# Optimization experiments

Measured on AMD Instinct MI355X. Metric: run time of the kernel, lower is better.

## Reference

```python
import numpy as np
import jax
import jax.numpy as jnp
from jax import lax

D_MODEL = 1024
BATCH = 4
SEQ = 8192
DEPTH = 1

HEAD_DIM = 64
NSA_HEADS = 8
NSA_KV_HEADS = 2
NSA_GROUP = NSA_HEADS // NSA_KV_HEADS
MOBA_HEADS = 8
D_NSA = NSA_HEADS * HEAD_DIM
D_NSA_KV = NSA_KV_HEADS * HEAD_DIM
D_MOBA = MOBA_HEADS * HEAD_DIM
D_MIX = D_NSA + D_MOBA
N_NSA_BRANCHES = 3
ROPE_THETA = 500000.0
ROPE_DIM = HEAD_DIM // 4
CMP_BLOCK = 32
CMP_STRIDE = 16
CMP_HIDDEN = 4 * HEAD_DIM
SEL_BLOCK = 64
SEL_TOPK = 16
WINDOW = 512
NSA_Q_CHUNK = 64
MOBA_BLOCK = 256
MOBA_TOPK = 3
MOBA_Q_CHUNK = 32
LN_EPS = 1e-5
DEEPNORM_ALPHA = (2.0 * DEPTH) ** 0.25
DEEPNORM_BETA = (8.0 * DEPTH) ** -0.25
NEG_BIG = -1e30
POS_BIG = 1e30

PROJ_SIZES = (D_NSA, D_NSA_KV, D_NSA_KV, D_NSA_KV, D_NSA_KV, D_NSA_KV, D_NSA_KV,
              N_NSA_BRANCHES * NSA_HEADS, D_NSA, D_MOBA, D_MOBA, D_MOBA, D_MOBA)
VALUE_SLOTS = (2, 4, 6, 11)
D_PROJ = sum(PROJ_SIZES)
PROJ_OFFSETS = tuple(int(o) for o in np.cumsum(PROJ_SIZES)[:-1])


def rope_tables(T):
    inv_freq = ROPE_THETA ** (-jnp.arange(0, ROPE_DIM, 2, dtype=jnp.float32) / ROPE_DIM)
    ang = jnp.arange(T, dtype=jnp.float32)[:, None] * inv_freq[None, :]
    return jnp.cos(ang), jnp.sin(ang)


def partial_rope(x, cos, sin):
    half = ROPE_DIM // 2
    xr = x[..., :ROPE_DIM].astype(jnp.float32)
    x1, x2 = xr[..., :half], xr[..., half:]
    c = cos[None, :, None, :]
    s = sin[None, :, None, :]
    rot = jnp.concatenate([x1 * c - x2 * s, x2 * c + x1 * s], axis=-1).astype(x.dtype)
    return jnp.concatenate([rot, x[..., ROPE_DIM:]], axis=-1)


def masked_softmax(s, mask):
    s = jnp.where(mask, s.astype(jnp.float32), NEG_BIG)
    m = jnp.max(s, axis=-1, keepdims=True)
    e = jnp.where(mask, jnp.exp(s - m), 0.0)
    d = jnp.sum(e, axis=-1, keepdims=True)
    return e / jnp.where(d > 0, d, 1.0)


def layer_norm(h, gain, bias):
    hf = h.astype(jnp.float32)
    mu = jnp.mean(hf, axis=-1, keepdims=True)
    var = jnp.mean(jnp.square(hf - mu), axis=-1, keepdims=True)
    y = (hf - mu) * lax.rsqrt(var + LN_EPS) * gain.astype(jnp.float32) + bias.astype(jnp.float32)
    return y.astype(h.dtype)


def gather_blocks(blocks, idx):
    return jax.vmap(jax.vmap(lambda bl, ix: bl[ix]))(blocks, idx)


def compress(kv, pos, w1, b1, w2):
    B, T, G, d = kv.shape
    n_per = CMP_BLOCK // CMP_STRIDE
    nc0 = T // CMP_STRIDE
    nc = nc0 - n_per + 1
    ch = kv.reshape(B, nc0, CMP_STRIDE, G, d)
    blocks = jnp.concatenate([ch[:, i:i + nc] for i in range(n_per)], axis=2)
    blocks = blocks + pos[None, None, :, None, :]
    flat = blocks.transpose(0, 3, 1, 2, 4).reshape(B, G, nc, CMP_BLOCK * d)
    return jax.nn.silu(flat @ w1 + b1) @ w2


def nsa_attention(q, k_cmp, v_cmp, k_slc, v_slc, k_win, v_win, gate_logits,
                  cmp_pos_k, cmp_w1_k, cmp_b1_k, cmp_w2_k,
                  cmp_pos_v, cmp_w1_v, cmp_b1_v, cmp_w2_v, cos, sin):
    B, T = q.shape[0], q.shape[1]
    G, R, d = NSA_KV_HEADS, NSA_GROUP, HEAD_DIM
    scale = d ** -0.5

    def to_groups(a):
        return a.reshape(B, T, G, R, d).transpose(0, 2, 3, 1, 4)

    q_raw = to_groups(q)
    q_rot = to_groups(partial_rope(q, cos, sin))

    kc = compress(k_cmp, cmp_pos_k, cmp_w1_k, cmp_b1_k, cmp_w2_k)
    vc = compress(v_cmp, cmp_pos_v, cmp_w1_v, cmp_b1_v, cmp_w2_v)
    nc = kc.shape[2]
    ns = T // SEL_BLOCK
    ks = partial_rope(k_slc, cos, sin).transpose(0, 2, 1, 3).reshape(B, G, ns, SEL_BLOCK, d)
    vs = v_slc.transpose(0, 2, 1, 3).reshape(B, G, ns, SEL_BLOCK, d)
    pad = ((0, 0), (0, 0), (WINDOW, 0), (0, 0))
    kw = jnp.pad(partial_rope(k_win, cos, sin).transpose(0, 2, 1, 3), pad)
    vw = jnp.pad(v_win.transpose(0, 2, 1, 3), pad)
    gates = jax.nn.sigmoid(gate_logits.astype(jnp.float32)).reshape(B, T, G, R, N_NSA_BRANCHES)
    gates = gates.transpose(0, 2, 3, 1, 4)

    c_start = jnp.arange(nc)[:, None] * CMP_STRIDE
    s_start = jnp.arange(ns)[None, :] * SEL_BLOCK
    overlap = ((c_start < s_start + SEL_BLOCK) & (c_start + CMP_BLOCK > s_start)).astype(jnp.float32)
    cmp_end = jnp.arange(nc) * CMP_STRIDE + CMP_BLOCK - 1
    n_sel = min(SEL_TOPK, ns)
    Qc = NSA_Q_CHUNK
    blk_ids = jnp.arange(ns)

    def chunk(c):
        s0 = c * Qc
        t = s0 + jnp.arange(Qc)
        qr = lax.dynamic_slice_in_dim(q_rot, s0, Qc, axis=3)
        qn = lax.dynamic_slice_in_dim(q_raw, s0, Qc, axis=3)
        g = lax.dynamic_slice_in_dim(gates, s0, Qc, axis=3)

        sc = jnp.einsum('bghqd,bgcd->bghqc', qn, kc) * scale
        pc = masked_softmax(sc, cmp_end[None, :] <= t[:, None])
        o_cmp = jnp.einsum('bghqc,bgcd->bghqd', pc.astype(vc.dtype), vc)

        imp = jnp.einsum('bghqc,cs->bgqs', pc, overlap)
        qblk = (t // SEL_BLOCK)[:, None]
        forced = (blk_ids[None, :] == 0) | (blk_ids[None, :] == qblk) | (blk_ids[None, :] == qblk - 1)
        imp = jnp.where(forced, POS_BIG, jnp.where(blk_ids[None, :] > qblk, NEG_BIG, imp))
        _, idx = lax.top_k(imp, n_sel)
        gk = gather_blocks(ks, idx)
        gv = gather_blocks(vs, idx)
        kpos = idx[..., None] * SEL_BLOCK + jnp.arange(SEL_BLOCK)
        ms = (kpos <= t[None, None, :, None, None]).reshape(B, G, 1, Qc, n_sel * SEL_BLOCK)
        ss = jnp.einsum('bghqd,bgqnld->bghqnl', qr, gk) * scale
        ps = masked_softmax(ss.reshape(B, G, R, Qc, n_sel * SEL_BLOCK), ms)
        ps = ps.reshape(ss.shape).astype(gv.dtype)
        o_slc = jnp.einsum('bghqnl,bgqnld->bghqd', ps, gv)

        kwin = lax.dynamic_slice_in_dim(kw, s0, Qc + WINDOW, axis=2)
        vwin = lax.dynamic_slice_in_dim(vw, s0, Qc + WINDOW, axis=2)
        kpos_w = (s0 - WINDOW + jnp.arange(Qc + WINDOW))[None, :]
        mw = (kpos_w <= t[:, None]) & (kpos_w > t[:, None] - WINDOW) & (kpos_w >= 0)
        sw = jnp.einsum('bghqd,bgkd->bghqk', qr, kwin) * scale
        pw = masked_softmax(sw, mw).astype(vwin.dtype)
        o_win = jnp.einsum('bghqk,bgkd->bghqd', pw, vwin)

        o = g[..., 0:1] * o_cmp + g[..., 1:2] * o_slc + g[..., 2:3] * o_win
        return o.astype(q.dtype)

    out = lax.map(chunk, jnp.arange(T // Qc))
    return out.transpose(1, 0, 4, 2, 3, 5).reshape(B, T, D_NSA)


def moba_attention(q, k, v, cos, sin):
    B, T = q.shape[0], q.shape[1]
    H, d, MB = MOBA_HEADS, HEAD_DIM, MOBA_BLOCK
    scale = d ** -0.5
    nb = max(-(-T // MB), 2)
    Tp = nb * MB
    pad = ((0, 0), (0, Tp - T), (0, 0), (0, 0))
    qp = jnp.pad(partial_rope(q, cos, sin), pad).transpose(0, 2, 1, 3)
    kp = jnp.pad(partial_rope(k, cos, sin), pad).transpose(0, 2, 1, 3)
    vp = jnp.pad(v, pad).transpose(0, 2, 1, 3)
    kb = kp.reshape(B, H, nb, MB, d)
    vb = vp.reshape(B, H, nb, MB, d)
    kmean = jnp.mean(kb.astype(jnp.float32), axis=3)
    k_top = min(MOBA_TOPK, nb - 1)
    Qc = MOBA_Q_CHUNK
    blk_ids = jnp.arange(nb)

    def chunk(c):
        s0 = c * Qc
        own = s0 // MB
        t = s0 + jnp.arange(Qc)
        qc = lax.dynamic_slice_in_dim(qp, s0, Qc, axis=2)
        sg = jnp.einsum('bhqd,bhnd->bhqn', qc.astype(jnp.float32), kmean)
        sg = jnp.where(blk_ids < own, sg, NEG_BIG)
        _, idx = lax.top_k(sg, k_top)
        valid = idx < own
        gk = gather_blocks(kb, idx)
        gv = gather_blocks(vb, idx)
        sp = jnp.einsum('bhqd,bhqnld->bhqnl', qc, gk).reshape(B, H, Qc, k_top * MB)
        mp = jnp.broadcast_to(valid[..., None], (B, H, Qc, k_top, MB)).reshape(B, H, Qc, k_top * MB)
        ko = lax.dynamic_slice_in_dim(kp, own * MB, MB, axis=2)
        vo = lax.dynamic_slice_in_dim(vp, own * MB, MB, axis=2)
        so = jnp.einsum('bhqd,bhld->bhql', qc, ko)
        mo = jnp.broadcast_to((own * MB + jnp.arange(MB))[None, :] <= t[:, None], so.shape)
        s = jnp.concatenate([sp, so], axis=-1) * scale
        m = jnp.concatenate([mp, mo], axis=-1)
        p = masked_softmax(s, m).astype(v.dtype)
        pp = p[..., :k_top * MB].reshape(B, H, Qc, k_top, MB)
        o = jnp.einsum('bhqnl,bhqnld->bhqd', pp, gv) + jnp.einsum('bhql,bhld->bhqd', p[..., k_top * MB:], vo)
        return o.astype(q.dtype)

    out = lax.map(chunk, jnp.arange(Tp // Qc))
    return out.transpose(1, 0, 3, 2, 4).reshape(B, Tp, D_MOBA)[:, :T]


def hybrid_layer(x, w_in, cmp_pos_k, cmp_w1_k, cmp_b1_k, cmp_w2_k,
                 cmp_pos_v, cmp_w1_v, cmp_b1_v, cmp_w2_v, w_out, ln_gain, ln_bias, cos, sin):
    B, T, _ = x.shape
    proj = x @ w_in
    (nsa_q, nsa_kc, nsa_vc, nsa_ks, nsa_vs, nsa_kw, nsa_vw, nsa_g, nsa_z,
     moba_q, moba_k, moba_v, moba_z) = jnp.split(proj, list(PROJ_OFFSETS), axis=-1)

    def heads(a, h):
        return a.reshape(B, T, h, HEAD_DIM)

    y_nsa = nsa_attention(heads(nsa_q, NSA_HEADS),
                          heads(nsa_kc, NSA_KV_HEADS), heads(nsa_vc, NSA_KV_HEADS),
                          heads(nsa_ks, NSA_KV_HEADS), heads(nsa_vs, NSA_KV_HEADS),
                          heads(nsa_kw, NSA_KV_HEADS), heads(nsa_vw, NSA_KV_HEADS),
                          nsa_g, cmp_pos_k, cmp_w1_k, cmp_b1_k, cmp_w2_k,
                          cmp_pos_v, cmp_w1_v, cmp_b1_v, cmp_w2_v, cos, sin)
    y_moba = moba_attention(heads(moba_q, MOBA_HEADS), heads(moba_k, MOBA_HEADS),
                            heads(moba_v, MOBA_HEADS), cos, sin)
    y = jnp.concatenate([y_nsa * jax.nn.silu(nsa_z), y_moba * jax.nn.silu(moba_z)], axis=-1)
    sub = y @ w_out
    return layer_norm(DEEPNORM_ALPHA * x + sub, ln_gain, ln_bias)


def setup_inputs(seed: int = 0) -> dict:
    key = jax.random.key(seed)
    ks = jax.random.split(key, 13)
    f32 = jnp.float32
    col_scale = np.ones((D_PROJ,), np.float32)
    starts = (0,) + PROJ_OFFSETS
    for slot in VALUE_SLOTS:
# ... rest of the reference not shown
```

## Files before the change

### kernel.hip

```cpp
#include <hip/hip_runtime.h>
#include <hip/hip_cooperative_groups.h>
#include <cstdio>
#include <cstdint>
namespace cg = cooperative_groups;
#define DI __device__ __forceinline__
namespace pg8 {
#define PG8_LAS __attribute__((address_space(3)))
typedef unsigned short bf16_t;
typedef short bf16x8 __attribute__((ext_vector_type(8)));
typedef float f32x4 __attribute__((ext_vector_type(4)));
typedef unsigned u32x4 __attribute__((ext_vector_type(4)));
constexpr int BM = 256, BK = 64, HALF = 128, HTB = HALF * BK * 2  , STAGE_BYTES = 8 * HTB, NXCD = 8, WGM = 8;

__host__ __device__ __forceinline__ int lds_byte(int r, int c) { const int st = (r >> 4) * 2 + (c >> 5), rr = r & 15, cc = c & 31, ob = rr * 64 + cc * 2; return st * 1024 + (ob ^ (((ob >> 9) & 1) << 5)); }
__host__ __device__ __forceinline__ void stage_rc(int b, int& R, int& C) { const int st = b / 1024, sb = b % 1024, swz = sb ^ (((sb >> 9) & 1) << 5); R = (st >> 1) * 16 + swz / 64; C = (st & 1) * 32 + (swz % 64) / 2; }
__host__ __device__ __forceinline__ int perm32(int rho) { const int n = rho >> 4, i = rho & 15; return 8 * (i >> 2) + 4 * n + (i & 3); }

struct Unit { int pm, pn; };
struct Gemm { const bf16_t* A; const bf16_t* Bt; int M, N, K; };

struct StaticOrder {
    int nM, nN, nwg, G, c;
    __host__ __device__ void init(int M, int N, int G_, int c_) { nM = M / BM; nN = N / BM; nwg = nM * nN; G = G_; c = c_; }
    __host__ __device__ bool next(int i, Unit& u) const {
// ... 258 lines not shown
}
DI void pv_tile(f32x16 (&o)[2], lcptr Vs, const f32x16& p0, const f32x16& p1, int lane, int hi) {
    lcptr vb = Vs + ((lane >> 4) & 1) * 32 + (lane & 3) * 8 + (4 * hi + ((lane & 15) >> 2)) * 64;
    bf16x8 pf[4]; pf[0] = pack8(p0, 0); pf[1] = pack8(p0, 8); pf[2] = pack8(p1, 0); pf[3] = pack8(p1, 8);
#pragma unroll
    for (int dh = 0; dh < 2; ++dh)
#pragma unroll
        for (int ks = 0; ks < 4; ++ks) {
            const s16x4 lo = vtr(vb + dh * 4096 + ks * 1024), hh = vtr(vb + dh * 4096 + ks * 1024 + 512);
            const bf16x8 vf = (bf16x8){lo[0], lo[1], lo[2], lo[3], hh[0], hh[1], hh[2], hh[3]};
            o[dh] = MFMA32(vf, pf[ks], o[dh]);
        }
}
DI float mask_scale(f32x16& p0, f32x16& p1, int klo, int khi, int hi) {
    const bool full = (klo <= 0) && (khi >= 63), none = (khi < klo) || (khi < 0) || (klo > 63);
    float mx;
    if (__all(full || none)) {
        const float bias = full ? 0.f : -INFINITY;
        float a = fmaxf(p0[0], p1[0]);
#pragma unroll
        for (int r = 1; r < 16; ++r) a = fmaxf(a, fmaxf(p0[r], p1[r]));
#pragma unroll
        for (int r = 0; r < 16; ++r) { p0[r] = p0[r] * L2E + bias; p1[r] = p1[r] * L2E + bias; }
        mx = a * L2E + bias;
    } else {
        const int lo2 = klo - 4 * hi, hi2 = khi - 4 * hi;
        float a = -INFINITY;
#pragma unroll
        for (int r = 0; r < 16; ++r) { const int kc = (r & 3) + 8 * (r >> 2);
            p0[r] = (kc >= lo2 && kc <= hi2) ? p0[r] * L2E : -INFINITY; p1[r] = (kc + 32 >= lo2 && kc + 32 <= hi2) ? p1[r] * L2E : -INFINITY; a = fmaxf(a, fmaxf(p0[r], p1[r])); }
        mx = a;
    }
    return fmaxf(mx, xhalf(mx));
}
DI void tile_online(lcptr slot, const bf16x8 (&qr)[4], int klo, int khi, float& m, float& l, f32x16 (&o)[2], int lane, int r32, int hi) {
    { const bool none = (khi < klo) || (khi < 0) || (klo > 63); if (__all(none)) return; }
    f32x16 p0, p1; qk_tile(p0, p1, slot, qr, r32, hi);
    const float mt = mask_scale(p0, p1, klo, khi, hi);
    const float mn = fmaxf(m, mt), alpha = __builtin_amdgcn_exp2f(m - mn); m = mn;
    float s = 0.f;
#pragma unroll
    for (int r = 0; r < 16; ++r) { p0[r] = __builtin_amdgcn_exp2f(p0[r] - mn); p1[r] = __builtin_amdgcn_exp2f(p1[r] - mn); s += p0[r] + p1[r]; }
    l = l * alpha + s;
#pragma unroll
    for (int r = 0; r < 16; ++r) { o[0][r] *= alpha; o[1][r] *= alpha; }
    pv_tile(o, slot + 8192, p0, p1, lane, hi);
}
constexpr float THR = 4.0f;
DI float max3f(float a, float b, float c) { return __builtin_fmaxf(__builtin_fmaxf(a, b), c); }
DI void tile_online2(lcptr slot, const bf16x8 (&qr)[4], int klo, int khi, float& mneg, bool& has, float& l, f32x16 (&o)[2], int lane, int r32, int hi) {
    const bool full = (klo <= 0) && (khi >= 63), none = (khi < klo) || (khi < 0) || (klo > 63);
    if (__all(none)) return;
    f32x16 p0, p1;
    { const float cinit = none ? -INFINITY : mneg;
#pragma unroll
      for (int r = 0; r < 16; ++r) { p0[r] = cinit; p1[r] = cinit; }
      lcptr kb = slot + hi * 1024 + r32 * 16;
#pragma unroll
      for (int d0 = 0; d0 < 4; ++d0) {
          const bf16x8 b0 = *(const LAS bf16x8*)(kb + d0 * 2048), b1 = *(const LAS bf16x8*)(kb + d0 * 2048 + 512);
          p0 = MFMA32(b0, qr[d0], p0); p1 = MFMA32(b1, qr[d0], p1);
      } }
    if (!__all(full || none)) {
        const int lo2 = klo - 4 * hi, hi2 = khi - 4 * hi;
#pragma unroll
        for (int r = 0; r < 16; ++r) { const int kc = (r & 3) + 8 * (r >> 2);
            p0[r] = (kc >= lo2 && kc <= hi2) ? p0[r] : -INFINITY; p1[r] = (kc + 32 >= lo2 && kc + 32 <= hi2) ? p1[r] : -INFINITY; }
    }
    float rm;
    { float a = max3f(p0[0], p0[1], p1[0]), b = max3f(p0[2], p0[3], p1[1]); a = max3f(a, p1[2], p1[3]);
#pragma unroll
      for (int r = 4; r < 16; r += 4) { a = max3f(a, p0[r], p0[r + 1]); b = max3f(b, p0[r + 2], p0[r + 3]); a = max3f(a, p1[r], p1[r + 1]); b = max3f(b, p1[r + 2], p1[r + 3]); }
      rm = fmaxf(a, b); rm = fmaxf(rm, xhalf(rm)); }
    const bool trig = has ? (rm > THR) : (rm > -INFINITY);
    if (__any(trig)) {
        const float dl = trig ? rm : 0.f;
        const float f = has ? __builtin_amdgcn_exp2f(-dl) : 1.0f;
        mneg -= dl; has = has || trig;
#pragma unroll
        for (int r = 0; r < 16; ++r) { p0[r] -= dl; p1[r] -= dl; }
        l *= f;
#pragma unroll
        for (int r = 0; r < 16; ++r) { o[0][r] *= f; o[1][r] *= f; }
    }
    float s0 = 0.f, s1 = 0.f;
#pragma unroll
    for (int r = 0; r < 16; ++r) { p0[r] = __builtin_amdgcn_exp2f(p0[r]); p1[r] = __builtin_amdgcn_exp2f(p1[r]); s0 += p0[r]; s1 += p1[r]; }
    l += s0 + s1;
    pv_tile(o, slot + 8192, p0, p1, lane, hi);
}
DI void tile_stats(lcptr slot, const bf16x8 (&qr)[4], int klo, int khi, float& m, float& l, int r32, int hi) {
    f32x16 p0, p1; qk_tile(p0, p1, slot, qr, r32, hi);
    const float mt = mask_scale(p0, p1, klo, khi, hi);
    const float mn = fmaxf(m, mt), alpha = __builtin_amdgcn_exp2f(m - mn); m = mn;
    float s = 0.f;
#pragma unroll
    for (int r = 0; r < 16; ++r) s += __builtin_amdgcn_exp2f(p0[r] - mn) + __builtin_amdgcn_exp2f(p1[r] - mn);
    l = l * alpha + s;
}
DI void tile_final(lcptr slot, const bf16x8 (&qr)[4], int klo, int khi, float m, float inv, f32x16 (&o)[2], float& carry, LAS float* imp_row  , bool writer, int lane, int r32, int hi) {
    f32x16 p0, p1; qk_tile(p0, p1, slot, qr, r32, hi);
    (void)mask_scale(p0, p1, klo, khi, hi);
#pragma unroll
    for (int r = 0; r < 16; ++r) { p0[r] = __builtin_amdgcn_exp2f(p0[r] - m) * inv; p1[r] = __builtin_amdgcn_exp2f(p1[r] - m) * inv; }
    float y3[8];
#pragma unroll
    for (int x = 0; x < 4; ++x) { y3[x] = xhalf(p0[4 * x + 3]); y3[4 + x] = xhalf(p1[4 * x + 3]); }
#pragma unroll
    for (int x = 0; x < 8; ++x) {
        const float bs = (x < 4) ? (p0[4 * x] + p0[4 * x + 1]) + (p0[4 * x + 2] + p0[4 * x + 3]) : (p1[4 * (x - 4)] + p1[4 * (x - 4) + 1]) + (p1[4 * (x - 4) + 2] + p1[4 * (x - 4) + 3]);
        const float prev = (x == 0) ? carry : y3[x == 0 ? 0 : x - 1];
        float v = bs + (hi ? y3[x] : prev);
        v += __shfl_xor(v, 1); v += __shfl_xor(v, 2);
        if (writer) imp_row[2 * x + hi] = v;
    }
    carry = y3[7];
    pv_tile(o, slot + 8192, p0, p1, lane, hi);
}
struct AP {
    unsigned char* ws;
#define AP_PTR(name, T_, off) DI T_* name() const { return (T_*)(ws + (off)); }
    AP_PTR(QN, const bf16_t, 80ull << 20) AP_PTR(QR, const bf16_t, 112ull << 20) AP_PTR(KCC, const bf16_t, (2ull << 20) + 256 * 1024) AP_PTR(VCC, const bf16_t, (2ull << 20) + 768 * 1024)
    AP_PTR(KS, const bf16_t, 160ull << 20) AP_PTR(VS, const bf16_t, 168ull << 20) AP_PTR(KW, const bf16_t, 176ull << 20) AP_PTR(VW, const bf16_t, 184ull << 20)
    AP_PTR(ZS, const bf16_t, 192ull << 20) AP_PTR(MQ, const bf16_t, 256ull << 20) AP_PTR(MK, const bf16_t, 288ull << 20) AP_PTR(MV, const bf16_t, 320ull << 20)
    AP_PTR(GT, const float, 352ull << 20) AP_PTR(KM, const float, 2ull << 20) AP_PTR(Y, bf16_t, 16ull << 20)
#undef AP_PTR
};
#define TILE_LOOP(NT, KPTR_EXPR, VPTR_EXPR, NEEDV, BOUNDS_STMT, COMPUTE_STMT) \
  { u32x4 kr_ = {0u, 0u, 0u, 0u}, vr_ = {0u, 0u, 0u, 0u}; \
    { const int i = 0; (void)i; stage_load(KPTR_EXPR, VPTR_EXPR, wid, lane, kr_, vr_, NEEDV); } \
    stage_write(lds, wid, lane, kr_, vr_, NEEDV); __syncthreads(); \
    const int nt_ = (NT); \
    for (int i_ = 0; i_ < nt_; ++i_) { \
      const bool more_ = i_ + 1 < nt_; \
      if (more_) { const int i = i_ + 1; (void)i; stage_load(KPTR_EXPR, VPTR_EXPR, wid, lane, kr_, vr_, NEEDV); } \
      { const int i = i_; (void)i; lcptr slot = lds + (i_ & 1) * 16384; int klo, khi; BOUNDS_STMT; COMPUTE_STMT; } \
      if (more_) stage_write(lds + ((i_ + 1) & 1) * 16384, wid, lane, kr_, vr_, NEEDV); \
      __syncthreads(); } }
DI void zero2(f32x16 (&o)[2]) {
#pragma unroll
    for (int r = 0; r < 16; ++r) { o[0][r] = 0.f; o[1][r] = 0.f; }
}
DI void load_q(bf16x8 (&qr)[4], const bf16_t* qrow, int hi) {
#pragma unroll
    for (int d0 = 0; d0 < 4; ++d0) qr[d0] = *(const bf16x8*)(qrow + 16 * d0 + 8 * hi);
}
DI float bf_lo(unsigned w) { return __uint_as_float(w << 16); }
DI float bf_hi(unsigned w) { return __uint_as_float(w & 0xffff0000u); }
DI void write_y(const f32x16 (&o)[2], float scale, const bf16_t* zrow, bf16_t* yrow, int hi) {
#pragma unroll
    for (int dh = 0; dh < 2; ++dh)
#pragma unroll
        for (int gq = 0; gq < 4; ++gq) {
            const int d = 32 * dh + 8 * gq + 4 * hi;
            const u32x2 z = *(const u32x2*)(zrow + d);
            u32x2 w; w.x = pg8::cvtpk(o[dh][4 * gq] * scale * bf_lo(z.x), o[dh][4 * gq + 1] * scale * bf_hi(z.x)); w.y = pg8::cvtpk(o[dh][4 * gq + 2] * scale * bf_lo(z.y), o[dh][4 * gq + 3] * scale * bf_hi(z.y));
            *(u32x2*)(yrow + d) = w;
        }
}
DI void nsa_item(const AP& P, lptr lds, int b, int g, int c, int wid, int lane) {
    const int r32 = lane & 31, hi = lane >> 5, qi = r32 >> 2, hh = r32 & 3, H = 4 * g + hh;
    const int tq = 64 * c + 8 * wid + qi;
    const size_t qoff = ((size_t)(b * 8 + H) * SEQ + tq) * 64;
    const size_t row = (size_t)b * SEQ + tq;
    bf16x8 qr[4]; load_q(qr, P.QN() + qoff, hi);
    const float* gp = P.GT() + row * 32 + H * 3; const float g0 = gp[0], g1 = gp[1], g2 = gp[2];
    f32x16 o[2];
    LAS float* otl = (LAS float*)(lds + 69632) + (wid * 64 + lane);
    const int ntok = (4 * c + 3) < 511 ? (4 * c + 3) : 511, ntc = (ntok + 63) >> 6;
    const bf16_t* kcc = P.KCC() + (size_t)(b * 2 + g) * 512 * 64; const bf16_t* vcc = P.VCC() + (size_t)(b * 2 + g) * 512 * 64;
    int khi_abs = (tq - 31) >> 4; khi_abs = khi_abs < 510 ? khi_abs : 510;
    float m = NEG_INIT, l = 0.f;
    TILE_LOOP(ntc, kcc + i * 4096, vcc + i * 4096, false, { klo = -64 * i; khi = khi_abs - 64 * i; }, tile_stats(slot, qr, klo, khi, m, l, r32, hi));
    l += xhalf(l);
    { const float inv = l > 0.f ? 1.0f / l : 0.f; float carry = 0.f; zero2(o);
      LAS float* imp = (LAS float*)(lds + 32768) + (8 * wid + qi) * 128;
      TILE_LOOP(ntc, kcc + i * 4096, vcc + i * 4096, true, { klo = -64 * i; khi = khi_abs - 64 * i; }, tile_final(slot, qr, klo, khi, m, inv, o, carry, imp + 16 * i, hh == 0, lane, r32, hi));
#pragma unroll
      for (int r = 0; r < 16; ++r) { otl[r * 512] = g0 * o[0][r]; otl[(16 + r) * 512] = g0 * o[1][r]; } }
    LAS unsigned* selb = (LAS unsigned*)(lds + 65536);
    for (int q2 = 0; q2 < 8; ++q2) {
        unsigned long long s0, s1;
        if (c <= 15) { s0 = (2ull << c) - 1ull; s1 = 0ull; }
        else {
            const LAS float* ir = (const LAS float*)(lds + 32768) + (8 * wid + q2) * 128;
            const float v0 = ir[lane], v1 = ir[64 + lane];
            const int nc2 = c - 2;
            const unsigned k0 = (lane >= 1 && lane <= nc2) ? __float_as_uint(v0) + 1u : 0u, k1 = (lane + 64 <= nc2) ? __float_as_uint(v1) + 1u : 0u;
            unsigned lo = 1u, hb = 0x7f800002u; unsigned long long m0 = 0ull, m1 = 0ull; bool exact = false;
            while (hb - lo > 1u) {
                const unsigned mid = lo + ((hb - lo) >> 1);
                m0 = __ballot(k0 >= mid); m1 = __ballot(k1 >= mid);
                const int cnt = __popcll(m0) + __popcll(m1);
                if (cnt == 13) { exact = true; break; }
                if (cnt > 13) lo = mid; else hb = mid;
            }
            if (!exact) {
                const unsigned long long gg0 = __ballot(k0 > lo), gg1 = __ballot(k1 > lo), e0 = __ballot(k0 == lo), e1 = __ballot(k1 == lo);
                const int need = 13 - __popcll(gg0) - __popcll(gg1);
                const unsigned long long lt = (1ull << lane) - 1ull;
                const int r0 = __popcll(e0 & lt), r1 = __popcll(e0) + __popcll(e1 & lt);
                m0 = gg0 | __ballot(k0 == lo && r0 < need); m1 = gg1 | __ballot(k1 == lo && r1 < need);
            }
            s0 = m0 | 1ull; s1 = m1;
            if (c - 1 < 64) s0 |= 1ull << (c - 1); else s1 |= 1ull << (c - 65);
            if (c < 64) s0 |= 1ull << c; else s1 |= 1ull << (c - 64);
        }
        if (lane == 0) { LAS unsigned* sp = selb + (8 * wid + q2) * 4; sp[0] = (unsigned)s0; sp[1] = (unsigned)(s0 >> 32); sp[2] = (unsigned)s1; sp[3] = (unsigned)(s1 >> 32); }
    }
    const unsigned sb0 = selb[(8 * wid + qi) * 4 + 0], sb1 = selb[(8 * wid + qi) * 4 + 1], sb2 = selb[(8 * wid + qi) * 4 + 2], sb3 = selb[(8 * wid + qi) * 4 + 3];
    load_q(qr, P.QR() + qoff, hi);
    const bf16_t* ks = P.KS() + (size_t)(b * 2 + g) * SEQ * 64; const bf16_t* vs = P.VS() + (size_t)(b * 2 + g) * SEQ * 64;
    float mneg = 0.f; bool has = false; l = 0.f; zero2(o);
    TILE_LOOP(c + 1, ks + (size_t)i * 4096, vs + (size_t)i * 4096, true,
              { klo = 0; const unsigned w = i < 32 ? sb0 : i < 64 ? sb1 : i < 96 ? sb2 : sb3; khi = (i == c) ? (tq - 64 * c) : (((w >> (i & 31)) & 1u) ? 63 : -1); },
              tile_online2(slot, qr, klo, khi, mneg, has, l, o, lane, r32, hi));
    l += xhalf(l);
    { const float f = l > 0.f ? g1 / l : 0.f;
#pragma unroll
      for (int r = 0; r < 16; ++r) { otl[r * 512] += f * o[0][r]; otl[(16 + r) * 512] += f * o[1][r]; } }
    const bf16_t* kw = P.KW() + (size_t)(b * 2 + g) * SEQ * 64; const bf16_t* vw = P.VW() + (size_t)(b * 2 + g) * SEQ * 64;
    const int j0 = c > 8 ? c - 8 : 0;
    mneg = 0.f; has = false; l = 0.f; zero2(o);
    TILE_LOOP(c - j0 + 1, kw + (size_t)(j0 + i) * 4096, vw + (size_t)(j0 + i) * 4096, true,
              { const int base = 64 * (j0 + i); klo = tq - 511 - base; khi = tq - base; },
              tile_online2(slot, qr, klo, khi, mneg, has, l, o, lane, r32, hi));
    l += xhalf(l);
    { const float f = l > 0.f ? g2 / l : 0.f;
#pragma unroll
      for (int r = 0; r < 16; ++r) { o[0][r] = otl[r * 512] + f * o[0][r]; o[1][r] = otl[(16 + r) * 512] + f * o[1][r]; } }
    write_y(o, 1.0f, P.ZS() + row * 1024 + H * 64, P.Y() + row * 1024 + H * 64, hi);
}
DI void moba_item(const AP& P, lptr lds, int b, int h, int own, int wid, int lane, int tid) {
    const int r32 = lane & 31, hi = lane >> 5;
    const int tq = 256 * own + 32 * wid + r32;
    const size_t hb = (size_t)(b * 8 + h) * SEQ * 64;
    const size_t row = (size_t)b * SEQ + tq;
    bf16x8 qr[4]; load_q(qr, P.MQ() + hb + (size_t)tq * 64, hi);
    unsigned bits = 0u;
    if (own <= 3) bits = (1u << own) - 1u;
    else {
        { const int j = tid >> 4, d4 = (tid & 15) * 4;
          const f32x4 km = *(const f32x4*)(P.KM() + ((size_t)(b * 8 + h) * 32 + j) * 64 + d4);
          const unsigned h01 = pg8::cvtpk(km[0], km[1]), h23 = pg8::cvtpk(km[2], km[3]);
          const unsigned l01 = pg8::cvtpk(km[0] - bf_lo(h01), km[1] - bf_hi(h01)), l23 = pg8::cvtpk(km[2] - bf_lo(h23), km[3] - bf_hi(h23));
          const int off = (d4 >> 3) * 1024 + j * 16 + (d4 & 7) * 2;
          *(LAS u32x2*)(lds + off) = (u32x2){h01, h23}; *(LAS u32x2*)(lds + 16384 + off) = (u32x2){l01, l23}; }
        __syncthreads();
        f32x16 sg;
#pragma unroll
        for (int r = 0; r < 16; ++r) sg[r] = 0.f;
        { lcptr kb = lds + hi * 1024 + r32 * 16;
#pragma unroll
          for (int d0 = 0; d0 < 4; ++d0) { const bf16x8 a = *(const LAS bf16x8*)(kb + d0 * 2048), a2 = *(const LAS bf16x8*)(kb + 16384 + d0 * 2048); sg = MFMA32(a, qr[d0], sg); sg = MFMA32(a2, qr[d0], sg); } }
#pragma unroll
        for (int r = 0; r < 16; ++r) if (crow(r, hi) >= own) sg[r] = -INFINITY;
#pragma unroll
        for (int rd = 0; rd < 3; ++rd) {
            float best = sg[0]; int bj = crow(0, hi);
#pragma unroll
            for (int r = 1; r < 16; ++r) if (sg[r] > best) { best = sg[r]; bj = crow(r, hi); }
            const float ob = xhalf(best); const int oj = __shfl_xor(bj, 32);
            if (ob > best || (ob == best && oj < bj)) { best = ob; bj = oj; }
            if (best > -INFINITY) bits |= 1u << bj;
#pragma unroll
            for (int r = 0; r < 16; ++r) if (crow(r, hi) == bj) sg[r] = -INFINITY;
        }
        __syncthreads();
    }
    const bf16_t* mk = P.MK() + hb; const bf16_t* mv = P.MV() + hb;
    float mneg = 0.f, l = 0.f; bool has = false; f32x16 o[2]; zero2(o);
    TILE_LOOP(4 * (own + 1), mk + (size_t)i * 4096, mv + (size_t)i * 4096, true,
              { const int j = i >> 2; klo = 0; khi = (j < own) ? (((bits >> j) & 1u) ? 63 : -1) : (tq - 64 * i); },
              tile_online2(slot, qr, klo, khi, mneg, has, l, o, lane, r32, hi));
    l += xhalf(l);
    write_y(o, l > 0.f ? 1.0f / l : 0.f, P.ZS() + row * 1024 + 512 + h * 64, P.Y() + row * 1024 + 512 + h * 64, hi);
}
}
using att::lptr; using att::lcptr;
using pg8::bf16_t; using pg8::bf16x8; using pg8::u32x4; using pg8::f32x4;
constexpr int NWAVES = 8, NTHREADS = 512;
constexpr int BATCH = 4, T = 8192, DM = 1024, M = BATCH * T;
constexpr int NPROJ = 4096;
constexpr float LN_EPS = 1e-5f;
constexpr size_t MiB = 1u << 20;
constexpr size_t WS_CTL = 0;
constexpr size_t WS_ROPE = 1 * MiB;
constexpr size_t WS_B1P = WS_ROPE + 512 * 1024;
constexpr size_t WS_KM = 2 * MiB;
constexpr size_t WS_KCC = WS_KM + 256 * 1024;
constexpr size_t WS_VCC = WS_KCC + 512 * 1024;
constexpr size_t WS_W2T = WS_VCC + 512 * 1024;
constexpr size_t WS_W1T = 4 * MiB;
constexpr size_t WS_WOT = 6 * MiB;
constexpr size_t WS_WT = 8 * MiB;
constexpr size_t WS_XB = 16 * MiB;
constexpr size_t WS_Y = WS_XB;
constexpr size_t WS_QN = 80 * MiB, WS_QR = 112 * MiB;
constexpr size_t WS_KC = 144 * MiB, WS_VC = 152 * MiB, WS_KS = 160 * MiB, WS_VS = 168 * MiB, WS_KW = 176 * MiB, WS_VW = 184 * MiB;
constexpr size_t WS_ZS = 192 * MiB;
constexpr size_t WS_MQ = 256 * MiB, WS_MK = 288 * MiB, WS_MV = 320 * MiB;
constexpr size_t WS_GT = 352 * MiB;
constexpr size_t WS_END = 356 * MiB;
constexpr int LDS_BYTES = 135168;

static_assert(WS_QN == (80ull << 20) && WS_QR == (112ull << 20) && WS_KCC == (2ull << 20) + 256 * 1024 && WS_VCC == (2ull << 20) + 768 * 1024 && WS_KS == (160ull << 20) && WS_VS == (168ull << 20) && WS_KW == (176ull << 20) && WS_VW == (184ull << 20) && WS_ZS == (192ull << 20) && WS_MQ == (256ull << 20) && WS_MK == (288ull << 20) && WS_MV == (320ull << 20) && WS_GT == (352ull << 20) && WS_KM == (2ull << 20) && WS_Y == (16ull << 20) && WS_KC == (144ull << 20) && WS_VC == (152ull << 20) && WS_ROPE == (1ull << 20), "AP / EpiProj offsets");
struct Args { const float* in[13]; float* out; unsigned char* ws; int ph_lo, ph_hi; };

DI unsigned pk2(float lo, float hi) { return pg8::cvtpk(lo, hi); }
template <class Map> DI void transpose_item(const float* W, int ldw, Map srccol, bf16_t* WT, int K, LAS float* scr, int kb, int nb, int lane) {
    const int k0 = 64 * kb, n0 = 32 * nb; const int sc = srccol(n0 + (lane & 31));
#pragma unroll 8
    for (int i = 0; i < 32; ++i) { const int kk = 2 * i + (lane >> 5); scr[kk * 33 + (lane & 31)] = sc >= 0 ? W[(size_t)(k0 + kk) * ldw + sc] : 0.f; }
    asm volatile("s_waitcnt lgkmcnt(0)" ::: "memory");
    const int c = lane & 7;
#pragma unroll
    for (int j = 0; j < 4; ++j) { const int n = (lane >> 3) + 8 * j; const LAS float* s = scr + (8 * c) * 33 + n;
        u32x4 o; o.x = pk2(s[0 * 33], s[1 * 33]); o.y = pk2(s[2 * 33], s[3 * 33]); o.z = pk2(s[4 * 33], s[5 * 33]); o.w = pk2(s[6 * 33], s[7 * 33]);
        *(u32x4*)(WT + (size_t)(n0 + n) * K + k0 + 8 * c) = o; }
    asm volatile("s_waitcnt lgkmcnt(0)" ::: "memory");
}
struct MapIdent { DI int operator()(int n) const { return n; } };
struct MapProj { DI int operator()(int n) const { return n < 1280 ? n : n < 3840 ? n + 24 : n < 3864 ? n - 2560 : -1; } };
DI float wave_sum(float v) {
#pragma unroll
    for (int o = 1; o < 64; o <<= 1) v += __shfl_xor(v, o);
    return v;
}
DI void sincos_d(double a, double& s, double& c) {
    const double q = __builtin_rint(a * 0.63661977236758134308);
    double r = __builtin_fma(-q, 1.57079632679489655800e+00, a); r = __builtin_fma(-q, 6.12323399573676603587e-17, r);
    const double r2 = r * r;
    double ps = -1.0 / 1307674368000.0; ps = ps * r2 + 1.0 / 6227020800.0; ps = ps * r2 - 1.0 / 39916800.0; ps = ps * r2 + 1.0 / 362880.0; ps = ps * r2 - 1.0 / 5040.0; ps = ps * r2 + 1.0 / 120.0; ps = ps * r2 - 1.0 / 6.0; ps = ps * r2 * r + r;
    double pc = 1.0 / 20922789888000.0; pc = pc * r2 - 1.0 / 87178291200.0; pc = pc * r2 + 1.0 / 479001600.0; pc = pc * r2 - 1.0 / 3628800.0; pc = pc * r2 + 1.0 / 40320.0; pc = pc * r2 - 1.0 / 720.0; pc = pc * r2 + 1.0 / 24.0; pc = pc * r2 - 0.5; pc = pc * r2 + 1.0;
    const int qi = (int)((long long)q & 3);
    s = (qi == 0) ? ps : (qi == 1) ? pc : (qi == 2) ? -ps : -pc;
    c = (qi == 0) ? pc : (qi == 1) ? -ps : (qi == 2) ? -pc : ps;
}
struct Frame { lptr lds; int tid, lane, wave, G, bx; };

DI void p0_prep(const Args& a, const Frame& F) {
    unsigned char* ws = a.ws;
    LAS float* scr = (LAS float*)(F.lds + F.wave * 16384);
    const int gw = F.bx * NWAVES + F.wave, NGW = F.G * NWAVES;
    if (F.bx == 0 && F.tid < 64) ((unsigned*)(ws + WS_CTL))[F.tid] = 0u;
    constexpr int I0 = 16 * 128, I1 = 16 * 32, I2 = 32 * 8, I3 = 4 * 2, I4 = 128;
    constexpr int NITEMS = I0 + I1 + 2 * I2 + 2 * I3 + I4;
    for (int it = gw; it < NITEMS; it += NGW) {
        int r = it;
        if (r < I0) { transpose_item(a.in[1], 3864, MapProj(), (bf16_t*)(ws + WS_WT), 1024, scr, r / 128, r % 128, F.lane); continue; } r -= I0;
        if (r < I1) { transpose_item(a.in[10], 1024, MapIdent(), (bf16_t*)(ws + WS_WOT), 1024, scr, r / 32, r % 32, F.lane); continue; } r -= I1;
        if (r < 2 * I2) { const int kv = r / I2; r %= I2; transpose_item(a.in[kv ? 7 : 3], 256, MapIdent(), (bf16_t*)(ws + WS_W1T) + (size_t)kv * 256 * 2048, 2048, scr, r / 8, r % 8, F.lane); continue; } r -= 2 * I2;
        if (r < 2 * I3) { const int kv = r / I3; r %= I3; transpose_item(a.in[kv ? 9 : 5], 64, MapIdent(), (bf16_t*)(ws + WS_W2T) + (size_t)kv * 64 * 256, 256, scr, r / 2, r % 2, F.lane); continue; } r -= 2 * I3;
        {
            float* pp = (float*)(ws + WS_B1P) + (size_t)r * 512;
#pragma unroll
            for (int e = 0; e < 8; ++e) { const int idx = e * 64 + F.lane, kv = idx >> 8, n = idx & 255; const float* pos = a.in[kv ? 6 : 2]; const float* w1 = a.in[kv ? 7 : 3];
                float s = 0.f;
#pragma unroll
                for (int k = 0; k < 16; ++k) s += pos[16 * r + k] * w1[(size_t)(16 * r + k) * 256 + n];
                pp[idx] = s; }
        }
    }
    { const f32x4* x4 = (const f32x4*)a.in[0]; u32x4* xb = (u32x4*)(ws + WS_XB); const size_t n8 = (size_t)M * DM / 8, stride = (size_t)F.G * NTHREADS;
      for (size_t i = (size_t)F.bx * NTHREADS + F.tid; i < n8; i += stride) { const f32x4 v0 = x4[2 * i], v1 = x4[2 * i + 1]; u32x4 o; o.x = pk2(v0[0], v0[1]); o.y = pk2(v0[2], v0[3]); o.z = pk2(v1[0], v1[1]); o.w = pk2(v1[2], v1[3]); xb[i] = o; } }
    { float* rp = (float*)(ws + WS_ROPE);
      for (int i = F.bx * NTHREADS + F.tid; i < T * 8; i += F.G * NTHREADS) { const int t = i >> 3, f = i & 7;
          const float invf = f == 0 ? 1.0f : f == 1 ? 0.19392274f : f == 2 ? 0.03760603f : f == 3 ? 0.0072926646f : f == 4 ? 0.0014142136f : f == 5 ? 0.0002742482f : f == 6 ? 5.318296e-05f : 1.0313386e-05f;
          const float ang = (float)t * invf; double s, c; sincos_d((double)ang, s, c);
          rp[t * 16 + f] = (float)c; rp[t * 16 + 8 + f] = (float)s; } }
}
DI void p2_compress_item(const Args& a, const Frame& F, int item) {
    unsigned char* ws = a.ws;
    const int kv = item >> 6, bg = (item >> 3) & 7, ib = item & 7;
    const bf16_t* src = (const bf16_t*)(ws + (kv ? WS_VC : WS_KC)) + (size_t)bg * T * 64;
    const bf16_t* w1t = (const bf16_t*)(ws + WS_W1T) + (size_t)kv * 256 * 2048;
    const bf16_t* w2t = (const bf16_t*)(ws + WS_W2T) + (size_t)kv * 64 * 256;
    bf16_t* dst = (bf16_t*)(ws + (kv ? WS_VCC : WS_KCC)) + (size_t)bg * 512 * 64;
    LAS float* b1p = (LAS float*)(F.lds);
    LAS float* red = (LAS float*)(F.lds + 1024);
    LAS bf16_t* Hs = (LAS bf16_t*)(F.lds + 4096);
    const int lane = F.lane, wid = F.wave, r32 = lane & 31, hi = lane >> 5;
    { const int n = F.tid & 255, half = F.tid >> 8; const float* pp = (const float*)(ws + WS_B1P) + kv * 256 + n; float s = 0.f;
      for (int j = 0; j < 64; ++j) s += pp[(size_t)(half * 64 + j) * 512];
      red[half * 256 + n] = s; }
    __syncthreads();
    if (F.tid < 256) b1p[F.tid] = red[F.tid] + red[256 + F.tid] + a.in[kv ? 8 : 4][F.tid];
    __syncthreads();
    att::f32x16 acc0, acc1;
#pragma unroll
    for (int r = 0; r < 16; ++r) { acc0[r] = 0.f; acc1[r] = 0.f; }
    { int i0 = 64 * ib + r32, i1 = i0 + 32; i0 = i0 < 510 ? i0 : 510; i1 = i1 < 510 ? i1 : 510;
      const bf16_t* a0p = src + (size_t)i0 * 16 * 64 + 8 * hi; const bf16_t* a1p = src + (size_t)i1 * 16 * 64 + 8 * hi; const bf16_t* bp = w1t + (size_t)(32 * wid + r32) * 2048 + 8 * hi;
#pragma unroll 4
      for (int s = 0; s < 128; ++s) { const bf16x8 fa0 = *(const bf16x8*)(a0p + 16 * s), fa1 = *(const bf16x8*)(a1p + 16 * s), fb = *(const bf16x8*)(bp + 16 * s);
          acc0 = MFMA32(fa0, fb, acc0); acc1 = MFMA32(fa1, fb, acc1); } }
    { const int n = 32 * wid + r32; const float bb = b1p[n];
#pragma unroll
      for (int r = 0; r < 16; ++r) { const int i = att::crow(r, hi);
          Hs[i * 264 + n] = (bf16_t)(pg8::cvtpk(pg8::silu_f(acc0[r] + bb), 0.f) & 0xffffu); Hs[(i + 32) * 264 + n] = (bf16_t)(pg8::cvtpk(pg8::silu_f(acc1[r] + bb), 0.f) & 0xffffu); } }
    __syncthreads();
    if (wid < 4) {
        const int rt = wid >> 1, ct = wid & 1; att::f32x16 acc2;
#pragma unroll
        for (int r = 0; r < 16; ++r) acc2[r] = 0.f;
#pragma unroll
        for (int s = 0; s < 16; ++s) { const bf16x8 fa = *(const LAS bf16x8*)(Hs + (32 * rt + r32) * 264 + 16 * s + 8 * hi), fb = *(const bf16x8*)(w2t + (size_t)(32 * ct + r32) * 256 + 16 * s + 8 * hi);
            acc2 = MFMA32(fa, fb, acc2); }
#pragma unroll
        for (int r = 0; r < 16; ++r) { const int i = 64 * ib + 32 * rt + att::crow(r, hi); dst[(size_t)i * 64 + 32 * ct + r32] = (bf16_t)(pg8::cvtpk(acc2[r], 0.f) & 0xffffu); }
    }
    __syncthreads();
}
DI void p2_kmean_item(const Args& a, const Frame& F, int item) {
    const bf16_t* mk = (const bf16_t*)(a.ws + WS_MK) + (size_t)item * 256 * 64;
    const int c = F.lane & 7, rg = F.lane >> 3; float s[8];
#pragma unroll
    for (int i = 0; i < 8; ++i) s[i] = 0.f;
#pragma unroll 4
    for (int p = 0; p < 32; ++p) { const u32x4 v = *(const u32x4*)(mk + (size_t)(8 * p + rg) * 64 + 8 * c);
        s[0] += att::bf_lo(v.x); s[1] += att::bf_hi(v.x); s[2] += att::bf_lo(v.y); s[3] += att::bf_hi(v.y); s[4] += att::bf_lo(v.z); s[5] += att::bf_hi(v.z); s[6] += att::bf_lo(v.w); s[7] += att::bf_hi(v.w); }
#pragma unroll
    for (int i = 0; i < 8; ++i) { s[i] += __shfl_xor(s[i], 8); s[i] += __shfl_xor(s[i], 16); s[i] += __shfl_xor(s[i], 32); }
    if (rg == 0) { float* o = (float*)(a.ws + WS_KM) + (size_t)item * 64 + 8 * c;
        *(f32x4*)o = (f32x4){s[0], s[1], s[2], s[3]} * (1.0f / 256.0f); *(f32x4*)(o + 4) = (f32x4){s[4], s[5], s[6], s[7]} * (1.0f / 256.0f); }
}
DI void p5_ln(const Args& a, const Frame& F) {
    const int gw = F.bx * NWAVES + F.wave, NGW = F.G * NWAVES;
    const f32x4* gn = (const f32x4*)a.in[11] + F.lane; const f32x4* bs = (const f32x4*)a.in[12] + F.lane;
    for (int r = gw; r < M; r += NGW) {
        f32x4* xr = (f32x4*)(a.out + (size_t)r * DM) + F.lane; f32x4 v[4]; float s = 0.f;
#pragma unroll
        for (int j = 0; j < 4; ++j) { v[j] = xr[64 * j]; s += (v[j][0] + v[j][1]) + (v[j][2] + v[j][3]); }
        const float mean = wave_sum(s) * (1.0f / DM); float s2 = 0.f;
#pragma unroll
        for (int j = 0; j < 4; ++j) { v[j] = v[j] - mean; s2 += (v[j][0] * v[j][0] + v[j][1] * v[j][1]) + (v[j][2] * v[j][2] + v[j][3] * v[j][3]); }
        const float rstd = 1.0f / sqrtf(wave_sum(s2) * (1.0f / DM) + LN_EPS);
#pragma unroll
        for (int j = 0; j < 4; ++j) xr[64 * j] = v[j] * rstd * gn[64 * j] + bs[64 * j];
    }
}
__global__ void __launch_bounds__(NTHREADS, 2) hymba_fwd(Args args) {
    extern __shared__ __attribute__((aligned(16))) unsigned char lds_raw[];
    cg::grid_group grid = cg::this_grid();
    Frame F; F.lds = (lptr)lds_raw; F.tid = threadIdx.x; F.lane = F.tid & 63; F.wave = __builtin_amdgcn_readfirstlane(F.tid >> 6); F.G = gridDim.x; F.bx = blockIdx.x;
    unsigned char* ws = args.ws;
    const int lo = args.ph_lo, hi = args.ph_hi;
#define IN(k) (lo <= (k) && (k) < hi)
#define SEAM(k) do { if (IN(k) && IN((k) + 1)) grid.sync(); } while (0)
#ifndef REPEAT_MASK
#define REPEAT_MASK 0
#endif
#define NREP(k) (((REPEAT_MASK) >> (k)) & 1 ? 2 : 1)
    for (int rep = 0; rep < NREP(0); ++rep) { if (rep) grid.sync();
#ifndef SKIP_P0
    if (IN(0)) { p0_prep(args, F); }
#endif
    }
    SEAM(0);
    for (int rep = 0; rep < NREP(1); ++rep) { if (rep) grid.sync();
#ifndef SKIP_P1
    if (IN(1)) {
        pg8::Gemm g{(const bf16_t*)(ws + WS_XB), (const bf16_t*)(ws + WS_WT), M, NPROJ, DM}; pg8::StaticOrder S; S.init(M, NPROJ, F.G, F.bx);
        pg8::EpiProj E{ws};
        pg8::gemm_phase<pg8::EpiProj, pg8::StaticOrder, true, true>((PG8_LAS unsigned char*)F.lds, g, S, E);
    }
#endif
    }
    SEAM(1);
    for (int rep = 0; rep < NREP(2); ++rep) { if (rep) grid.sync();
#ifndef SKIP_P2
    if (IN(2)) {
        for (int it = F.bx; it < 128; it += F.G) p2_compress_item(args, F, it);
        const int gw = ((F.bx + F.G - 128 % F.G) % F.G) * NWAVES + F.wave;
        for (int it = gw; it < 1024; it += F.G * NWAVES) p2_kmean_item(args, F, it);
    }
#endif
    }
    SEAM(2);
    for (int rep = 0; rep < NREP(3); ++rep) { if (rep) grid.sync();
#ifndef SKIP_P3
    if (IN(3)) {
        att::AP P{ws};
#ifdef PROBE_ZERO_Y
        { u32x4* yb = (u32x4*)(ws + WS_Y); const size_t n8 = (size_t)M * DM / 8; for (size_t i = (size_t)F.bx * NTHREADS + F.tid; i < n8; i += (size_t)F.G * NTHREADS) yb[i] = (u32x4){0u, 0u, 0u, 0u}; }
#else
        unsigned* qctr = (unsigned*)(ws + WS_CTL) + rep;
        LAS unsigned* qw = (LAS unsigned*)(F.lds + 66560);
        for (;;) {
            if (F.tid == 0) *qw = atomicAdd(qctr, 1u);
            __syncthreads();
            const unsigned n = *qw;
            __syncthreads();
            if (n >= 2048u) break;
            const unsigned k = n >> 1;
            if ((n & 1u) == 0u) { const int c = 127 - (int)(k >> 3), bg = (int)(k & 7);
#ifndef SKIP_NSA
 att::nsa_item(P, F.lds, bg >> 1, bg & 1, c, F.wave, F.lane);
#endif
 }
            else { const int own = 31 - (int)(k >> 5), bh = (int)(k & 31);
#ifndef SKIP_MOBA
 att::moba_item(P, F.lds, bh >> 3, bh & 7, own, F.wave, F.lane, F.tid);
#endif
 }
        }
#endif
    }
#endif
    }
    SEAM(3);
    for (int rep = 0; rep < NREP(4); ++rep) { if (rep) grid.sync();
#ifndef SKIP_P4
    if (IN(4)) {
        pg8::Gemm g{(const bf16_t*)(ws + WS_Y), (const bf16_t*)(ws + WS_WOT), M, DM, DM}; pg8::StaticOrder S; S.init(M, DM, F.G, F.bx);
        pg8::EpiOut E{args.in[0], args.out, 1.189207115002721f};
        pg8::gemm_phase<pg8::EpiOut, pg8::StaticOrder, true, true>((PG8_LAS unsigned char*)F.lds, g, S, E);
    }
#endif
    SEAM(4);
    if (IN(5)) p5_ln(args, F);
    }
#undef IN
#undef SEAM
}
#ifndef N_LAUNCHES
#define N_LAUNCHES 1
#endif
extern "C" void kernel_launch(void* const* d_in, const int* in_sizes, int n_in, void* d_out, int out_size, void* d_ws, size_t ws_size, hipStream_t stream) {
    static int grid = 0;
    if (grid == 0) {
        if (n_in != 13 || in_sizes[0] != M * DM || out_size != M * DM || ws_size < WS_END) { fprintf(stderr, "kernel_launch: unexpected shapes (n_in %d, in0 %d, out %d, ws %zu)\n", n_in, n_in > 0 ? in_sizes[0] : -1, out_size, ws_size); grid = -1; return; }
        int dev = 0, cus = 0, per_cu = 0;
        (void)hipGetDevice(&dev); (void)hipDeviceGetAttribute(&cus, hipDeviceAttributeMultiprocessorCount, dev);
        if (hipFuncSetAttribute((const void*)hymba_fwd, hipFuncAttributeMaxDynamicSharedMemorySize, LDS_BYTES) != hipSuccess) { fprintf(stderr, "kernel_launch: hipFuncSetAttribute failed\n"); grid = -1; return; }
        if (hipOccupancyMaxActiveBlocksPerMultiprocessor(&per_cu, (const void*)hymba_fwd, NTHREADS, LDS_BYTES) != hipSuccess || per_cu < 1) { fprintf(stderr, "kernel_launch: occupancy query failed (%d)\n", per_cu); (void)hipGetLastError(); per_cu = 1; }
        grid = cus * (per_cu < 1 ? 1 : 1);
    }
    if (grid < 0) return;
    Args a{};
    for (int i = 0; i < 13; ++i) a.in[i] = (const float*)d_in[i];
    a.out = (float*)d_out; a.ws = (unsigned char*)d_ws;
#if N_LAUNCHES == 1
    a.ph_lo = 0; a.ph_hi = 6;
    void* kargs[] = {&a};
    hipError_t e = hipLaunchCooperativeKernel((const void*)hymba_fwd, dim3(grid), dim3(NTHREADS), kargs, LDS_BYTES, stream);
    if (e != hipSuccess) fprintf(stderr, "cooperative launch failed: %s (grid %d)\n", hipGetErrorString(e), grid);
#else
    for (int p = 0; p < 6; ++p) { a.ph_lo = p; a.ph_hi = p + 1; hipLaunchKernelGGL(hymba_fwd, dim3(grid), dim3(NTHREADS), LDS_BYTES, stream, a); }
#endif
}
```

Measured before the change: 1.723 ms.

## Replace cooperative grid.sync with hierarchical per-XCD atomic barrier

Adds a two-level software grid barrier in global memory. Blocks first arrive on a per-XCD counter, then one leader per XCD arrives on a top-level counter, and release is signalled through generation words. Phase seams after phase 0 use this barrier instead of cooperative grid.sync, with the aim of cutting cross-die atomic traffic and barrier latency. The cost is more LDS and control-word state, spin loops with a timeout escape, and added risk in memory-ordering correctness.

```diff
diff --git a/kernel.hip b/kernel.hip
--- a/kernel.hip
+++ b/kernel.hip
@@ -584,7 +584,9 @@
 constexpr size_t WS_MQ = 256 * MiB, WS_MK = 288 * MiB, WS_MV = 320 * MiB;
 constexpr size_t WS_GT = 352 * MiB;
 constexpr size_t WS_END = 356 * MiB;
-constexpr int LDS_BYTES = 135168;
+constexpr int LDS_BYTES = 136192;
+constexpr int LDS_MISC = 135168;
+constexpr int CW_BAR = 1024;
 
 static_assert(WS_QN == (80ull << 20) && WS_QR == (112ull << 20) && WS_KCC == (2ull << 20) + 256 * 1024 && WS_VCC == (2ull << 20) + 768 * 1024 && WS_KS == (160ull << 20) && WS_VS == (168ull << 20) && WS_KW == (176ull << 20) && WS_VW == (184ull << 20) && WS_ZS == (192ull << 20) && WS_MQ == (256ull << 20) && WS_MK == (288ull << 20) && WS_MV == (320ull << 20) && WS_GT == (352ull << 20) && WS_KM == (2ull << 20) && WS_Y == (16ull << 20) && WS_KC == (144ull << 20) && WS_VC == (152ull << 20) && WS_ROPE == (1ull << 20), "AP / EpiProj offsets");
 struct Args { const float* in[13]; float* out; unsigned char* ws; int ph_lo, ph_hi; };
@@ -619,13 +621,81 @@
     s = (qi == 0) ? ps : (qi == 1) ? pc : (qi == 2) ? -ps : -pc;
     c = (qi == 0) ? pc : (qi == 1) ? -ps : (qi == 2) ? -pc : ps;
 }
+#define XB_TMO      128
+#define XB_XCNT(j)  (256  + 64 * (j))
+#define XB_XSUB(j)  (1280 + 64 * (j))
+#define XB_XGEN(j)  (2304 + 64 * (j))
+#define XB_TOP      3328
+#define XB_TOPGEN   3392
+#define XCD_BAR_WORDS 3456
+#define XB_SPIN_CAP (1u << 18)
+
+__device__ __forceinline__ unsigned xb_ld(unsigned* p)              { return __hip_atomic_load(p, __ATOMIC_RELAXED, __HIP_MEMORY_SCOPE_AGENT); }
+__device__ __forceinline__ unsigned xb_add(unsigned* p, unsigned v) { return __hip_atomic_fetch_add(p, v, __ATOMIC_RELAXED, __HIP_MEMORY_SCOPE_AGENT); }
+__device__ __forceinline__ unsigned xb_xcc_id() { return (unsigned)__builtin_amdgcn_s_getreg((3 << 11) | 20) & 0xFu; }
+#define XB_SPIN(cond, bar) do { unsigned _sp = 0; while (cond) { __builtin_amdgcn_s_sleep(1); \
+    if ((++_sp & 255u) == 0u) { if (xb_ld(&(bar)[XB_TMO])) break; if (_sp > XB_SPIN_CAP) { atomicAdd(&(bar)[XB_TMO], 1u); break; } } } } while (0)
+
+struct XcdBarrier {
+    unsigned* bar; unsigned x;
+    volatile LAS unsigned* st;
+};
+
+__device__ __forceinline__ XcdBarrier xcd_barrier_post(unsigned* bar, volatile LAS unsigned* st) {
+    XcdBarrier b; b.bar = bar; b.x = xb_xcc_id(); b.st = st;
+    if (threadIdx.x == 0) (void)xb_add(&bar[XB_XCNT(b.x)], 1u);
+    return b;
+}
+__device__ __forceinline__ void xcd_barrier_complete(unsigned* bar, unsigned x, unsigned& nloc, unsigned& nx) {
+    const unsigned G = gridDim.x * gridDim.y * gridDim.z;
+    unsigned sum, cnt, mine, sp = 0u;
+    for (;;) {
+        sum = 0u; cnt = 0u; mine = 0u;
+#pragma unroll
+        for (unsigned j = 0; j < 16; ++j) { const unsigned c = xb_ld(&bar[XB_XCNT(j)]); sum += c; cnt += (c > 0u) ? 1u : 0u; mine = (j == x) ? c : mine; }
+        if (sum == G) break;
+        __builtin_amdgcn_s_sleep(1);
+        if ((++sp & 255u) == 0u) { if (xb_ld(&bar[XB_TMO])) break; if (sp > XB_SPIN_CAP) { atomicAdd(&bar[XB_TMO], 1u); break; } }
+    }
+    nloc = mine > 0u ? mine : 1u; nx = cnt > 0u ? cnt : 1u;
+}
+
+__device__ __forceinline__ void xcd_barrier(const XcdBarrier& b) {
+    asm volatile("s_waitcnt vmcnt(0)" ::: "memory");
+    __syncthreads();
+    if (threadIdx.x == 0) {
+        unsigned* bar = b.bar;
+        __builtin_amdgcn_s_waitcnt(0);
+        unsigned nloc = b.st[0], nx = b.st[1];
+        if (nloc == 0u) { xcd_barrier_complete(bar, b.x, nloc, nx); b.st[0] = nloc; b.st[1] = nx; }
+        const unsigned old = xb_add(&bar[XB_XSUB(b.x)], 1u);
+        const unsigned gen = old / nloc;
+        if (old + 1u == (gen + 1u) * nloc) {
+            __builtin_amdgcn_fence(__ATOMIC_RELEASE, "agent");
+            asm volatile("s_waitcnt vmcnt(0)" ::: "memory");
+            const unsigned og = xb_add(&bar[XB_TOP], 1u);
+            const unsigned tg = og / nx;
+            if (og + 1u == (tg + 1u) * nx) xb_add(&bar[XB_TOPGEN], 1u);
+            else XB_SPIN(xb_ld(&bar[XB_TOPGEN]) == tg, bar);
+            __builtin_amdgcn_fence(__ATOMIC_ACQUIRE, "agent");
+            xb_add(&bar[XB_XGEN(b.x)], 1u);
+            asm volatile("s_waitcnt vmcnt(0)" ::: "memory");
+        } else {
+            XB_SPIN(xb_ld(&bar[XB_XGEN(b.x)]) == gen, bar);
+            __builtin_amdgcn_fence(__ATOMIC_ACQUIRE, "agent");
+            asm volatile("s_waitcnt vmcnt(0)" ::: "memory");
+        }
+    }
+    __syncthreads();
+}
+
 struct Frame { lptr lds; int tid, lane, wave, G, bx; };
 
 DI void p0_prep(const Args& a, const Frame& F) {
     unsigned char* ws = a.ws;
     LAS float* scr = (LAS float*)(F.lds + F.wave * 16384);
     const int gw = F.bx * NWAVES + F.wave, NGW = F.G * NWAVES;
-    if (F.bx == 0 && F.tid < 64) ((unsigned*)(ws + WS_CTL))[F.tid] = 0u;
+    if (F.bx == 0) { for (int i = F.tid; i < CW_BAR + XCD_BAR_WORDS; i += NTHREADS) ((unsigned*)(ws + WS_CTL))[i] = 0u; }
     constexpr int I0 = 16 * 128, I1 = 16 * 32, I2 = 32 * 8, I3 = 4 * 2, I4 = 128;
     constexpr int NITEMS = I0 + I1 + 2 * I2 + 2 * I3 + I4;
     for (int it = gw; it < NITEMS; it += NGW) {
@@ -728,19 +798,26 @@
     Frame F; F.lds = (lptr)lds_raw; F.tid = threadIdx.x; F.lane = F.tid & 63; F.wave = __builtin_amdgcn_readfirstlane(F.tid >> 6); F.G = gridDim.x; F.bx = blockIdx.x;
     unsigned char* ws = args.ws;
     const int lo = args.ph_lo, hi = args.ph_hi;
+    if (F.tid < 2) ((LAS unsigned*)(F.lds + LDS_MISC))[F.tid] = 0u;
+    __syncthreads();
+    XcdBarrier xbar; xbar.bar = nullptr; xbar.x = 0; xbar.st = nullptr;
 #define IN(k) (lo <= (k) && (k) < hi)
-#define SEAM(k) do { if (IN(k) && IN((k) + 1)) grid.sync(); } while (0)
+#define SEAM(k) do { if (IN(k) && IN((k) + 1)) { if ((k) == 0 || !USE_XCD_BARRIER) grid.sync(); else xcd_barrier(xbar); } } while (0)
+#ifndef USE_XCD_BARRIER
+#define USE_XCD_BARRIER 1
+#endif
 #ifndef REPEAT_MASK
 #define REPEAT_MASK 0
 #endif
 #define NREP(k) (((REPEAT_MASK) >> (k)) & 1 ? 2 : 1)
-    for (int rep = 0; rep < NREP(0); ++rep) { if (rep) grid.sync();
+    for (int rep = 0; rep < NREP(0); ++rep) { if (rep) { if (USE_XCD_BARRIER) xcd_barrier(xbar); else grid.sync(); }
 #ifndef SKIP_P0
     if (IN(0)) { p0_prep(args, F); }
 #endif
     }
     SEAM(0);
-    for (int rep = 0; rep < NREP(1); ++rep) { if (rep) grid.sync();
+    if (USE_XCD_BARRIER && IN(0) && IN(1)) xbar = xcd_barrier_post((unsigned*)(ws + WS_CTL) + CW_BAR, (volatile LAS unsigned*)(F.lds + LDS_MISC));
+    for (int rep = 0; rep < NREP(1); ++rep) { if (rep) { if (USE_XCD_BARRIER) xcd_barrier(xbar); else grid.sync(); }
 #ifndef SKIP_P1
     if (IN(1)) {
         pg8::Gemm g{(const bf16_t*)(ws + WS_XB), (const bf16_t*)(ws + WS_WT), M, NPROJ, DM}; pg8::StaticOrder S; S.init(M, NPROJ, F.G, F.bx);
@@ -750,7 +827,7 @@
 #endif
     }
     SEAM(1);
-    for (int rep = 0; rep < NREP(2); ++rep) { if (rep) grid.sync();
+    for (int rep = 0; rep < NREP(2); ++rep) { if (rep) { if (USE_XCD_BARRIER) xcd_barrier(xbar); else grid.sync(); }
 #ifndef SKIP_P2
     if (IN(2)) {
         for (int it = F.bx; it < 128; it += F.G) p2_compress_item(args, F, it);
@@ -760,7 +837,7 @@
 #endif
     }
     SEAM(2);
-    for (int rep = 0; rep < NREP(3); ++rep) { if (rep) grid.sync();
+    for (int rep = 0; rep < NREP(3); ++rep) { if (rep) { if (USE_XCD_BARRIER) xcd_barrier(xbar); else grid.sync(); }
 #ifndef SKIP_P3
     if (IN(3)) {
         att::AP P{ws};
@@ -792,7 +869,7 @@
 #endif
     }
     SEAM(3);
-    for (int rep = 0; rep < NREP(4); ++rep) { if (rep) grid.sync();
+    for (int rep = 0; rep < NREP(4); ++rep) { if (rep) { if (USE_XCD_BARRIER) xcd_barrier(xbar); else grid.sync(); }
 #ifndef SKIP_P4
     if (IN(4)) {
         pg8::Gemm g{(const bf16_t*)(ws + WS_Y), (const bf16_t*)(ws + WS_WOT), M, DM, DM}; pg8::StaticOrder S; S.init(M, DM, F.G, F.bx);
```

Result: faster. 1.624 ms (-5.8%).
